# Performance work log

Measured on AMD Instinct MI355X. Metric: run time of the kernel, lower is better.

The kernel has to match this reference:

```python
import math
import jax, jax.numpy as jnp
from jax import lax

D_MODEL = 1024
BATCH = 32
SEQ = 256
DEPTH = 2
DEC_BATCH = 2
DEC_SEQ = 2048
PAST_LEN = 512

GRID_W = 64
N_AH_LAYERS = (DEPTH + 1) // 2
N_ML_LAYERS = DEPTH // 2
A_HEADS = 4
A_KV_HEADS = 2
A_GROUP = A_HEADS // A_KV_HEADS
A_HEAD_DIM = 128
A_Q = A_HEADS * A_HEAD_DIM
A_KV = A_KV_HEADS * A_HEAD_DIM
Q_BLOCK = 128
ROPE_THETA = 10000.0
HY_CH = D_MODEL // 2
HY_BANDS = 8
HY_EMB = 1 + 2 * HY_BANDS
HY_W = 64
HY_TARGET = 1e-2
HY_FAST_PCT = 0.3
HY_SLOW_PCT = 1.5
HY_MAX_DECAY = math.log(HY_TARGET) / HY_FAST_PCT
HY_MIN_DECAY = math.log(HY_TARGET) / HY_SLOW_PCT
AH_IN = A_Q + 2 * A_KV + 3 * HY_CH
AH_OUT = A_Q + HY_CH
ML_HEADS = 8
ML_HEAD_DIM = D_MODEL // ML_HEADS
ML_W = ML_HEADS * ML_HEAD_DIM
ML_IN = 4 * ML_W + 4 * ML_HEADS
ML_CHUNK = 64
D_FF = 2816
NORM_EPS = 1e-6
NEG_BIG = -1e30


def rms_norm(x, g):
    xf = x.astype(jnp.float32)
    y = xf * lax.rsqrt(jnp.mean(xf * xf, axis=-1, keepdims=True) + NORM_EPS)
    return (y * g.astype(jnp.float32)).astype(x.dtype)


def modulate(x, g, shift, scale):
    return rms_norm(x, g) * (1.0 + scale) + shift


def dwconv3(x, w, b):
    L = x.shape[1]
    xp = jnp.pad(x, ((0, 0), (1, 1), (0, 0)))
    return xp[:, :L] * w[0] + xp[:, 1:L + 1] * w[1] + xp[:, 2:] * w[2] + b


def axial_rope(L):
    rows = L // GRID_W
    row = jnp.repeat(jnp.arange(rows, dtype=jnp.float32), GRID_W)
    col = jnp.tile(jnp.arange(GRID_W, dtype=jnp.float32), rows)
    n_freq = A_HEAD_DIM // 4
    inv = ROPE_THETA ** (-jnp.arange(n_freq, dtype=jnp.float32) / n_freq)
    ang = jnp.concatenate([row[:, None] * inv, col[:, None] * inv], axis=-1)
    return jnp.cos(ang), jnp.sin(ang)


def apply_rope(x, cos, sin):
    half = x.shape[-1] // 2
    xf = x.astype(jnp.float32)
    x1, x2 = xf[..., :half], xf[..., half:]
    c, s = cos[None, :, None, :], sin[None, :, None, :]
    return jnp.concatenate([x1 * c - x2 * s, x1 * s + x2 * c], axis=-1).astype(x.dtype)


def block_attention(q, k, v):
    B, Lq = q.shape[0], q.shape[1]
    nb = Lq // Q_BLOCK
    qb = q.astype(jnp.float32).reshape(B, nb, Q_BLOCK, A_KV_HEADS, A_GROUP, A_HEAD_DIM)
    qb = jnp.moveaxis(qb, 1, 0)
    kf, vf = k.astype(jnp.float32), v.astype(jnp.float32)
    scale = A_HEAD_DIM ** -0.5

    def one_block(qi):
        s = jnp.einsum('bqkgd,bskd->bkgqs', qi, kf) * scale
        p = jax.nn.softmax(s, axis=-1)
        return jnp.einsum('bkgqs,bskd->bqkgd', p, vf)

    o = lax.map(one_block, qb)
    return jnp.moveaxis(o, 0, 1).reshape(B, Lq, A_Q).astype(q.dtype)


def hyena_filters(L, w1, b1, w2, b2, w3, b3, sin_freq):
    t = jnp.linspace(0.0, 1.0, L, dtype=jnp.float32)
    bands = jnp.arange(1, HY_BANDS + 1, dtype=jnp.float32)
    ang = 2.0 * jnp.pi * t[:, None] * bands
    z = jnp.concatenate([t[:, None], jnp.cos(ang), jnp.sin(ang)], axis=-1)
    h = jnp.sin(sin_freq[0] * (z @ w1 + b1))
    h = jnp.sin(sin_freq[1] * (h @ w2 + b2))
    filt = (h @ w3 + b3).astype(jnp.float32)
    deltas = jnp.abs(jnp.linspace(HY_MIN_DECAY, HY_MAX_DECAY, HY_CH, dtype=jnp.float32))
    window = jnp.exp(-t[:, None] * deltas)
    filt = filt.reshape(L, 2, HY_CH) * window[:, None, :]
    return filt[:, 0], filt[:, 1]


def long_conv(v, h):
    L = v.shape[1]
    n = 2 * L
    V = jnp.fft.rfft(v, n=n, axis=1)
    Hf = jnp.fft.rfft(h, n=n, axis=0)
    return jnp.fft.irfft(V * Hf[None], n=n, axis=1)[:, :L]


def hyena_mixer(u, conv_w, conv_b, w1, b1, w2, b2, w3, b3, sin_freq, skip):
    L = u.shape[1]
    uc = dwconv3(u, conv_w, conv_b)
    x0, x1, v = uc[..., :HY_CH], uc[..., HY_CH:2 * HY_CH], uc[..., 2 * HY_CH:]
    v = (v * x1).astype(jnp.float32)
    h_f, h_b = hyena_filters(L, w1, b1, w2, b2, w3, b3, sin_freq)
    y = long_conv(v, h_f) + jnp.flip(long_conv(jnp.flip(v, axis=1), h_b), axis=1) + skip * v
    return (y * x0).astype(u.dtype)


def attn_hyena_mixer(x, lat, w_in, w_out, q_norm, k_norm, hy):
    B, L, _ = x.shape
    proj = x @ w_in
    q = rms_norm(proj[..., :A_Q].reshape(B, L, A_HEADS, A_HEAD_DIM), q_norm)
    k = rms_norm(proj[..., A_Q:A_Q + A_KV].reshape(B, L, A_KV_HEADS, A_HEAD_DIM), k_norm)
    v = proj[..., A_Q + A_KV:A_Q + 2 * A_KV].reshape(B, L, A_KV_HEADS, A_HEAD_DIM)
    u = proj[..., A_Q + 2 * A_KV:]
    if lat is None:
        k_all, v_all = k, v
    else:
        (cos, sin), ctx_k, ctx_v = lat
        q = apply_rope(q, cos, sin)
        k_all = jnp.concatenate([apply_rope(k, cos, sin), ctx_k.astype(k.dtype)], axis=1)
        v_all = jnp.concatenate([v, ctx_v.astype(v.dtype)], axis=1)
    attn = block_attention(q, k_all, v_all)
    hyo = hyena_mixer(u, *hy)
    out = jnp.concatenate([attn, hyo], axis=-1) @ w_out
    return out, k, v


def mlstm_chunked(q, k, v, ig, fg, C0, n0, m0):
    B, H, L, dh = q.shape
    nc = L // ML_CHUNK

    def chunks(a):
        return jnp.moveaxis(a.reshape(B, H, nc, ML_CHUNK, *a.shape[3:]), 2, 0)

    lower = jnp.tril(jnp.ones((ML_CHUNK, ML_CHUNK), dtype=bool))

    def step(carry, inp):
        C, n, m = carry
        qc, kc, vc, ic, lfc = inp
        b = jnp.cumsum(lfc, axis=-1)
        dmat = jnp.where(lower, b[..., :, None] - b[..., None, :] + ic[..., None, :], NEG_BIG)
        inter = b + m[..., None]
        mt = jnp.maximum(inter, jnp.max(dmat, axis=-1))
        w_intra = jnp.exp(dmat - mt[..., None])
        w_inter = jnp.exp(inter - mt)
        s = jnp.einsum('bhtd,bhsd->bhts', qc, kc) * w_intra
        num = w_inter[..., None] * jnp.einsum('bhvk,bhtk->bhtv', C, qc) + jnp.einsum('bhts,bhsv->bhtv', s, vc)
        den = w_inter * jnp.einsum('bhk,bhtk->bht', n, qc) + jnp.sum(s, axis=-1)
        h = num / jnp.maximum(jnp.abs(den), jnp.exp(-mt))[..., None]
        m_new = mt[..., -1]
        w_state = jnp.exp(b[..., -1] + m - m_new)
        w_tok = jnp.exp(b[..., -1:] - b + ic - m_new[..., None])
        C_new = w_state[..., None, None] * C + jnp.einsum('bhs,bhsv,bhsk->bhvk', w_tok, vc, kc)
        n_new = w_state[..., None] * n + jnp.einsum('bhs,bhsk->bhk', w_tok, kc)
        return (C_new, n_new, m_new), h

    (C, n, m), h = lax.scan(step, (C0, n0, m0),
                            (chunks(q), chunks(k), chunks(v), chunks(ig), chunks(jax.nn.log_sigmoid(fg))))
    h = jnp.moveaxis(h, 0, 2).reshape(B, H, L, dh)
    return h, (C, n, m)


def mlstm_mixer(x, C0, n0, m0, w_in, b_gates, conv_w, conv_b, head_norm, w_out):
    B, L, _ = x.shape
    proj = x @ w_in
    qk = jax.nn.silu(dwconv3(proj[..., :2 * ML_W], conv_w, conv_b))
    v = proj[..., 2 * ML_W:3 * ML_W]
    o = proj[..., 3 * ML_W:4 * ML_W]
    gates = (proj[..., 4 * ML_W:] + b_gates).astype(jnp.float32)
    gates = gates.reshape(B, L, 4, ML_HEADS).transpose(2, 0, 3, 1)

    def heads(a):
        return a.reshape(B, L, ML_HEADS, ML_HEAD_DIM).transpose(0, 2, 1, 3).astype(jnp.float32)

    q = heads(qk[..., :ML_W])
    k = heads(qk[..., ML_W:]) * (ML_HEAD_DIM ** -0.5)
    vh = heads(v)
    C0, n0, m0 = C0.astype(jnp.float32), n0.astype(jnp.float32), m0.astype(jnp.float32)
    h_f, (Cf, nf, mf) = mlstm_chunked(q, k, vh, gates[0], gates[2], C0[:, 0], n0[:, 0], m0[:, 0])

    def rev(a):
        return jnp.flip(a, axis=2)

    h_b, (Cb, nb, mb) = mlstm_chunked(rev(q), rev(k), rev(vh), rev(gates[1]), rev(gates[3]),
                                      C0[:, 1], n0[:, 1], m0[:, 1])
    h = (h_f + rev(h_b)).transpose(0, 2, 1, 3)
    h = rms_norm(h, head_norm.reshape(ML_HEADS, ML_HEAD_DIM)).reshape(B, L, ML_W).astype(x.dtype)
    out = (h * jax.nn.sigmoid(o)) @ w_out
    state = (jnp.stack([Cf, Cb], axis=1), jnp.stack([nf, nb], axis=1), jnp.stack([mf, mb], axis=1))
    return out, state


def conv_ffn(x, w_up, conv_w, conv_b, w_down):
    h = dwconv3(x @ w_up, conv_w, conv_b)
    return (jax.nn.gelu(h[..., :D_FF], approximate=False) * h[..., D_FF:]) @ w_down


def setup_inputs(seed: int = 0) -> dict:
    key = jax.random.key(seed)
    keys = iter(jax.random.split(key, 64))

    def nrm(shape, scale):
        return scale * jax.random.normal(next(keys), shape, jnp.float32)

    def gain(shape):
        return 1.0 + nrm(shape, 0.05)

    LA, LM = N_AH_LAYERS, N_ML_LAYERS
    inp = {}
    inp['x_prompt'] = nrm((BATCH, SEQ, D_MODEL), 1.0)
    inp['x_sample'] = nrm((DEC_BATCH, DEC_SEQ, D_MODEL), 1.0)
    inp['cache_attn_k'] = nrm((DEC_BATCH, LA, PAST_LEN, A_KV_HEADS, A_HEAD_DIM), 1.0)
    inp['cache_attn_v'] = nrm((DEC_BATCH, LA, PAST_LEN, A_KV_HEADS, A_HEAD_DIM), 1.0)
    inp['state_mlstm_C'] = nrm((DEC_BATCH, LM, 2, ML_HEADS, ML_HEAD_DIM, ML_HEAD_DIM), 0.3)
    inp['state_mlstm_n'] = nrm((DEC_BATCH, LM, 2, ML_HEADS, ML_HEAD_DIM), 0.3)
    inp['state_mlstm_m'] = jax.random.uniform(next(keys), (DEC_BATCH, LM, 2, ML_HEADS), jnp.float32, 0.0, 3.0)
    inp['c'] = nrm((DEC_BATCH, D_MODEL), 1.0)
    inp['c_ctx'] = nrm((D_MODEL,), 1.0)
    inp['w_mod'] = nrm((DEPTH, D_MODEL, 6 * D_MODEL), 0.5 * D_MODEL ** -0.5)
    inp['b_mod'] = nrm((DEPTH, 6 * D_MODEL), 0.1)
    inp['norm_mix_pre'] = gain((DEPTH, D_MODEL))
    inp['norm_mix_post'] = gain((DEPTH, D_MODEL))
    inp['norm_ffn_pre'] = gain((DEPTH, D_MODEL))
    inp['norm_ffn_post'] = gain((DEPTH, D_MODEL))
# ... rest of the reference not shown
```

## Files before the change

### kernel.hip

```cpp
#include <hip/hip_runtime.h>
#include <hip/hip_cooperative_groups.h>
#include <cstdio>
#include <cstdint>
namespace cg = cooperative_groups;

typedef unsigned short bf16_t;
typedef short bf16x8 __attribute__((ext_vector_type(8)));
typedef short s16x4 __attribute__((ext_vector_type(4)));
typedef float f32x4 __attribute__((ext_vector_type(4)));
typedef float f32x8 __attribute__((ext_vector_type(8)));
typedef float f32x16 __attribute__((ext_vector_type(16)));
typedef unsigned u32x4 __attribute__((ext_vector_type(4)));
typedef unsigned u32x2 __attribute__((ext_vector_type(2)));

constexpr int T_TOK = 12288, TPR = 8192;
constexpr int LDS_BYTES = 131072;
constexpr int NPH = 21;

constexpr size_t OFF_WIN0 = 0, OFF_WOUT0 = 5242880, OFF_WUP0 = 7340032, OFF_WUP1 = 18874368, OFF_WDN0 = 30408704,
                 OFF_WDN1 = 36175872, OFF_WIN1 = 41943040, OFF_WOUT1 = 50855936, OFF_MOD = 52953088, OFF_P = 53100544,
                 OFF_G = 191512576, WS_END = 260718592;
constexpr size_t P_QA = 62914560, P_KA = 75497472, P_VA = 82313216, P_X0 = 89128960;
constexpr size_t P_GT = 100663296, P_A2 = 102236160;
constexpr size_t G_VV = 25165824, G_HB = 25165824;
constexpr size_t O_K = 12582912, O_V = 14680064, O_C = 16777216, O_N = 25165824, O_M = 25231360;

struct Params { const float* in[39]; float* out; char* ws; };

typedef __bf16 nbf16x2 __attribute__((ext_vector_type(2)));
typedef float nf32x2 __attribute__((ext_vector_type(2)));
__device__ __forceinline__ unsigned cvtpk(float lo, float hi) {
  nf32x2 v = {lo, hi};
  nbf16x2 b = __builtin_convertvector(v, nbf16x2);
  return __builtin_bit_cast(unsigned, b);
}
__device__ __forceinline__ bf16_t f2bf(float f) { return (bf16_t)(cvtpk(f, 0.f) & 0xffffu); }
__device__ __forceinline__ float bf2f(bf16_t h) { return __uint_as_float(((unsigned)h) << 16); }
__device__ __forceinline__ float bflo(unsigned w) { return __uint_as_float(w << 16); }
__device__ __forceinline__ float bfhi(unsigned w) { return __uint_as_float(w & 0xffff0000u); }
__device__ __forceinline__ float wave_sum(float v) {
#pragma unroll
  for (int o = 32; o > 0; o >>= 1) v += __shfl_xor(v, o);
  return v;
}
__device__ __forceinline__ int llane() { int l; asm volatile("v_mbcnt_lo_u32_b32 %0, -1, 0\n\tv_mbcnt_hi_u32_b32 %0, -1, %0" : "=v"(l)); return l; }
__device__ __forceinline__ int ltid(int wv) { return (wv << 6) | llane(); }
__device__ __forceinline__ int opq() { int z; asm volatile("s_mov_b32 %0, 0" : "=s"(z)); return z; }
__device__ __forceinline__ float silu_f(float x) { return x / (1.f + __expf(-x)); }
__device__ __forceinline__ int crow(int r, int hi) { return (r & 3) + 8 * (r >> 2) + 4 * hi; }
__device__ __forceinline__ void unpack8(u32x4 w, float* f) {
  f[0] = bflo(w[0]); f[1] = bfhi(w[0]); f[2] = bflo(w[1]); f[3] = bfhi(w[1]);
  f[4] = bflo(w[2]); f[5] = bfhi(w[2]); f[6] = bflo(w[3]); f[7] = bfhi(w[3]);
}
__device__ __forceinline__ u32x4 pack8(const float* f) {
  u32x4 w = {cvtpk(f[0], f[1]), cvtpk(f[2], f[3]), cvtpk(f[4], f[5]), cvtpk(f[6], f[7])}; return w;
}

__device__ __forceinline__ void conv_w(const int wv, const float* __restrict__ W, bf16_t* __restrict__ Wt, int K, int N, int NP) {
  const int tidx = ltid(wv);
  extern __shared__ __attribute__((aligned(16))) char shm_raw[];
  float* tl = (float*)shm_raw;
  const int tid = tidx;
  const int ntn = NP / 64, ntiles = (K / 64) * ntn;
  for (int tile = blockIdx.x; tile < ntiles; tile += gridDim.x) {
    const int k0 = (tile / ntn) * 64, n0 = (tile % ntn) * 64;
    __syncthreads();
#pragma unroll
    for (int i = 0; i < 2; ++i) {
      int kr = (tid >> 4) + 32 * i, nc = (tid & 15) * 4;
      float4 v = make_float4(0.f, 0.f, 0.f, 0.f);
      if (n0 + nc < N) v = *(const float4*)(W + (long)(k0 + kr) * N + n0 + nc);
      float* d = tl + kr * 65 + nc; d[0] = v.x; d[1] = v.y; d[2] = v.z; d[3] = v.w;
    }
    __syncthreads();
    {
      int n = tid >> 3, kg = (tid & 7) * 8;
      u32x4 w;
      w[0] = cvtpk(tl[(kg + 0) * 65 + n], tl[(kg + 1) * 65 + n]);
      w[1] = cvtpk(tl[(kg + 2) * 65 + n], tl[(kg + 3) * 65 + n]);
      w[2] = cvtpk(tl[(kg + 4) * 65 + n], tl[(kg + 5) * 65 + n]);
      w[3] = cvtpk(tl[(kg + 6) * 65 + n], tl[(kg + 7) * 65 + n]);
      *(u32x4*)(Wt + (long)(n0 + n) * K + k0 + kg) = w;
    }
  }
  __syncthreads();
}

__device__ __forceinline__ void mod_phase(const int wv, const Params& p, const int zq, float* modv) {
  const int tidx = ltid(wv);
  extern __shared__ __attribute__((aligned(16))) char shm_raw[];
  float* red = (float*)shm_raw;
  const int tid = tidx;
  const float* cvec = p.in[zq + 7]; const float* cctx = p.in[zq + 8]; const float* bmod = p.in[zq + 10];
  for (int item = blockIdx.x; item < 192; item += gridDim.x) {
    const int l = item / 96, cb = (item % 96) * 64;
    const float* W = p.in[zq + 9] + (long)l * 1024 * 6144;
    const int cl = tid & 15, kg = tid >> 4;
    float a0[4] = {0, 0, 0, 0}, a1[4] = {0, 0, 0, 0}, a2[4] = {0, 0, 0, 0};
#pragma unroll 4
    for (int i = 0; i < 32; ++i) {
      int k = kg + 32 * i;
      float4 w = *(const float4*)(W + (long)k * 6144 + cb + cl * 4);
      float s0 = silu_f(cctx[k]), s1 = silu_f(cvec[k]), s2 = silu_f(cvec[1024 + k]);
      a0[0] += s0 * w.x; a0[1] += s0 * w.y; a0[2] += s0 * w.z; a0[3] += s0 * w.w;
      a1[0] += s1 * w.x; a1[1] += s1 * w.y; a1[2] += s1 * w.z; a1[3] += s1 * w.w;
      a2[0] += s2 * w.x; a2[1] += s2 * w.y; a2[2] += s2 * w.z; a2[3] += s2 * w.w;
    }
    __syncthreads();
#pragma unroll
    for (int j = 0; j < 4; ++j) {
      red[kg * 192 + 0 * 64 + cl * 4 + j] = a0[j];
      red[kg * 192 + 1 * 64 + cl * 4 + j] = a1[j];
      red[kg * 192 + 2 * 64 + cl * 4 + j] = a2[j];
    }
    __syncthreads();
    if (tid < 192) {
      float s = 0.f;
#pragma unroll 8
      for (int q = 0; q < 32; ++q) s += red[q * 192 + tid];
      int g = tid / 64, col = cb + (tid % 64);
      modv[(l * 3 + g) * 6144 + col] = s + bmod[l * 6144 + col];
    }
  }
  __syncthreads();
}

__device__ __forceinline__ void filt_phase(const int wv, const Params& p, const int zq, float* F256, float* F2048) {
  const int tidx = ltid(wv);
  extern __shared__ __attribute__((aligned(16))) char shm_raw[];
  float* z = (float*)shm_raw; float* h1 = z + 32; float* h2 = h1 + 64;
  const int tid = tidx;
  const float *w1 = p.in[zq + 25], *b1 = p.in[zq + 26], *w2 = p.in[zq + 27], *b2 = p.in[zq + 28], *w3 = p.in[zq + 29], *b3 = p.in[zq + 30], *sf = p.in[zq + 31], *skip = p.in[zq + 32];
  const float DMAX = -15.350567286626973f, DMIN = -3.0701134573253946f;
  for (int item = blockIdx.x; item < 2304; item += gridDim.x) {
    const int L = item < 256 ? 256 : 2048; const int i = item < 256 ? item : item - 256;
    float* F = item < 256 ? F256 : F2048;
    const float t = (float)i / (float)(L - 1);
    __syncthreads();
    if (tid < 17) {
      float v;
      if (tid == 0) v = t;
      else if (tid <= 8) v = cosf(6.283185307179586f * t * (float)tid);
      else v = sinf(6.283185307179586f * t * (float)(tid - 8));
      z[tid] = v;
    }
    __syncthreads();
    if (tid < 64) { float s = b1[tid];
#pragma unroll 1
      for (int j = 0; j < 17; ++j) s += z[j] * w1[j * 64 + tid]; h1[tid] = sinf(sf[tid] * s); }
    __syncthreads();
    if (tid < 64) { float s = b2[tid];
#pragma unroll 8
      for (int j = 0; j < 64; ++j) s += h1[j] * w2[j * 64 + tid]; h2[tid] = sinf(sf[64 + tid] * s); }
    __syncthreads();
    {
      const int ch = tid; float sfw = b3[ch], sbw = b3[512 + ch];
#pragma unroll 8
      for (int j = 0; j < 64; ++j) { float hh = h2[j]; sfw += hh * w3[j * 1024 + ch]; sbw += hh * w3[j * 1024 + 512 + ch]; }
      float delta = fabsf(DMIN + (DMAX - DMIN) * ((float)ch / 511.f));
      float win = expf(-t * delta); sfw *= win; sbw *= win;
      if (i == 0) F[(long)(L - 1) * 512 + ch] = sfw + sbw + skip[ch];
      else { F[(long)(L - 1 + i) * 512 + ch] = sfw; F[(long)(L - 1 - i) * 512 + ch] = sbw; }
    }
  }
  __syncthreads();
}

template <bool FROM_IN, bool HAS_R, bool HAS_A>
__device__ __forceinline__ void row_phase(const int wv, const Params& p, const int zq, const float* __restrict__ R, const float* __restrict__ postg,
                                          const float* __restrict__ modg, int gate_m, float* X,
                                          const float* __restrict__ preg, const float* __restrict__ mods, int shift_m, bf16_t* __restrict__ A) {
  const int tidx = ltid(wv);
  const int wid = wv, lane = tidx & 63;
  for (int row = blockIdx.x * 8 + wid; row < T_TOK; row += gridDim.x * 8) {
    const int g = row < TPR ? 0 : 1 + (row - TPR) / 2048;
    const float* mg = modg + g * 6144;
    const float* ms = mods + g * 6144;
    const float* xin = FROM_IN ? (row < TPR ? p.in[zq + 0] + (long)row * 1024 : p.in[zq + 1] + (long)(row - TPR) * 1024) : (const float*)X + (long)row * 1024;
    float4 x[4];
#pragma unroll
    for (int j = 0; j < 4; ++j) x[j] = *(const float4*)(xin + j * 256 + lane * 4);
    if (HAS_R) {
      float4 r[4]; float ss = 0.f;
#pragma unroll
      for (int j = 0; j < 4; ++j) { r[j] = *(const float4*)(R + (long)row * 1024 + j * 256 + lane * 4); ss += r[j].x * r[j].x + r[j].y * r[j].y + r[j].z * r[j].z + r[j].w * r[j].w; }
      ss = wave_sum(ss); const float rs = rsqrtf(ss * (1.f / 1024.f) + 1e-6f);
#pragma unroll
      for (int j = 0; j < 4; ++j) {
        float4 pg = *(const float4*)(postg + j * 256 + lane * 4);
        float4 gt = *(const float4*)(mg + gate_m * 1024 + j * 256 + lane * 4);
        x[j].x += gt.x * (r[j].x * rs * pg.x); x[j].y += gt.y * (r[j].y * rs * pg.y);
        x[j].z += gt.z * (r[j].z * rs * pg.z); x[j].w += gt.w * (r[j].w * rs * pg.w);
        *(float4*)(X + (long)row * 1024 + j * 256 + lane * 4) = x[j];
      }
    }
    if (HAS_A) {
      float ss = 0.f;
#pragma unroll
      for (int j = 0; j < 4; ++j) ss += x[j].x * x[j].x + x[j].y * x[j].y + x[j].z * x[j].z + x[j].w * x[j].w;
      ss = wave_sum(ss); const float rs = rsqrtf(ss * (1.f / 1024.f) + 1e-6f);
#pragma unroll
// ... 331 lines not shown
  SBAR(); qkt(pB0, pB1, (bf16_t*)((char*)K_lds + SHM_K), qr, r32, hi);
  finishSM(pA0, pA1, alA, l_reg, pa0, pa1, pa2, pa3); SBAR();
  pv_d0(o, vb0, pa0, pa1, pa2, pa3); partialSM(pB0, pB1, m_reg, mnB, alB);
  __syncthreads(); RESC(alB);
  finishSM(pB0, pB1, alB, l_reg, pa0, pa1, pa2, pa3); SBAR();
  pv_d0(o, vb0 + (int)SHM_V, pa0, pa1, pa2, pa3);
  if (hi == 0) li_l[r32] = l_reg; asm volatile("s_waitcnt lgkmcnt(0)" ::: "memory");
  float rli[16];
#pragma unroll
  for (int r = 0; r < 16; ++r) rli[r] = __builtin_amdgcn_rcpf(li_l[crow(r, hi)]);
  bf16_t* Ow = Ob + (long)(wid * QBLK) * LDO;
#pragma unroll
  for (int r = 0; r < 16; ++r) { int orow = crow(r, hi);
#pragma unroll
    for (int d0 = 0; d0 < 4; ++d0) Ow[(long)orow * LDO + d0 * 32 + r32] = f2bf(o[d0][r] * rli[r]); }
#undef SLOADA
#undef SLOADB
#undef SWRITEA
#undef SWRITEB
#undef SWAIT
#undef RESC
}

__device__ __forceinline__ void hyena_item(const float* __restrict__ F, const float* __restrict__ VV, const bf16_t* __restrict__ X0,
                                           bf16_t* __restrict__ AO, long rowbase, int L, int c, int t0) {
  float y[16], ring[16];
#pragma unroll
  for (int i = 0; i < 16; ++i) { y[i] = 0.f; ring[i] = F[(long)(t0 + i + L - 1) * 512 + c]; }
  const float* vp = VV + rowbase * 512 + c;
  const float* fp = F + (long)(t0 + L - 2) * 512 + c;
  for (int s0 = 0; s0 < L; s0 += 16) {
#pragma unroll
    for (int j = 0; j < 16; ++j) {
      const float vs = vp[(long)(s0 + j) * 512];
      const float nf = fp[-(long)(s0 + j) * 512];
#pragma unroll
      for (int i = 0; i < 16; ++i) y[i] += ring[(i - j) & 15] * vs;
      ring[(15 - j) & 15] = nf;
    }
  }
#pragma unroll
  for (int i = 0; i < 16; ++i) {
    long row = rowbase + t0 + i;
    AO[row * 1024 + 512 + c] = f2bf(y[i] * bf2f(X0[row * 512 + c]));
  }
}

__device__ __forceinline__ void mix0_phase(const int wv, const Params& p, const int zq, const bf16_t* QA, const bf16_t* KA, const bf16_t* VA, const float* VV,
                                           const bf16_t* X0, const float* F256, const float* F2048, bf16_t* AO) {
  extern __shared__ __attribute__((aligned(16))) char shm_raw[];
#ifndef NO_ATTN
  for (int it = blockIdx.x; it < 192; it += gridDim.x) {
    long rowb, krow; int h, seqk;
    if (it < 64) { const int qb = it % 8, b = it / 32; h = (it / 8) % 4; rowb = 8192 + (long)b * 2048 + qb * 256; krow = 8192 + (long)b * 2560; seqk = 2560; }
    else { const int j = it - 64; const int b = j / 4; h = j % 4; rowb = (long)b * 256; krow = rowb; seqk = 256; }
    __syncthreads();
    attn_dense_body(wv, QA + rowb * 512 + h * 128, KA + krow * 256 + (h >> 1) * 128, VA + krow * 256 + (h >> 1) * 128, AO + rowb * 1024 + h * 128, seqk, shm_raw);
  }
#endif
#ifndef NO_HYENA
  const int lane = llane(); const int wid = wv;
  {
    const int G = gridDim.x;
    for (int it = (blockIdx.x + G - 64) % G; it < 256; it += G) {
      const int b = it / 128, cgp = (it / 16) % 8, tg = it % 16;
      hyena_item(F2048, VV, X0, AO, 8192 + (long)b * 2048, 2048, cgp * 64 + lane, tg * 128 + wid * 16);
    }
    const int nl = G > 64 ? G - 64 : G, l0 = G > 64 ? (int)blockIdx.x - 64 : (int)blockIdx.x;
    if (l0 >= 0)
      for (int j = l0; j < 512; j += nl) {
        const int b = j / 16, cgp = (j / 2) % 8, tg = j % 2;
        hyena_item(F256, VV, X0, AO, (long)b * 256, 256, cgp * 64 + lane, tg * 128 + wid * 16);
      }
  }
#endif
  __syncthreads();
}

__device__ __forceinline__ float erf_as(float x) {
  const float ax = fabsf(x);
  const float t = __builtin_amdgcn_rcpf(fmaf(0.3275911f, ax, 1.f));
  float p = fmaf(1.061405429f, t, -1.453152027f);
  p = fmaf(p, t, 1.421413741f); p = fmaf(p, t, -0.284496736f); p = fmaf(p, t, 0.254829592f);
  const float r = 1.f - p * t * __expf(-ax * ax);
  return copysignf(r, x);
}
__device__ __forceinline__ float gelu_f(float x) { return 0.5f * x * (1.f + erf_as(x * 0.70710678118654752f)); }
__device__ __forceinline__ void ffn_act_phase(const int wv, const bf16_t* __restrict__ P, const float* __restrict__ cw, const float* __restrict__ cb, bf16_t* __restrict__ G) {
  const int tidx = ltid(wv);
  const int tid = tidx;
  if (tid >= 352) return;
  const int c8 = tid * 8;
  float w1[3][8], w2[3][8], b1[8], b2[8];
#pragma unroll
  for (int e = 0; e < 8; ++e) {
#pragma unroll
    for (int k = 0; k < 3; ++k) { w1[k][e] = cw[k * 5632 + c8 + e]; w2[k][e] = cw[k * 5632 + 2816 + c8 + e]; }
    b1[e] = cb[c8 + e]; b2[e] = cb[2816 + c8 + e];
  }
  for (int item = blockIdx.x; item < T_TOK / 16; item += gridDim.x) {
    const int r0 = item * 16;
    const int L = r0 < TPR ? 256 : 2048;
    const int tl0 = r0 < TPR ? r0 % 256 : (r0 - TPR) % 2048;
    float am[8], a0[8], ap[8], gm[8], g0[8], gp[8];
    const u32x4 z4 = {0u, 0u, 0u, 0u};
    {
      const bf16_t* b = P + (long)r0 * 5632 + c8;
      u32x4 x = (tl0 > 0) ? *(const u32x4*)(b - 5632) : z4; unpack8(x, am);
      x = (tl0 > 0) ? *(const u32x4*)(b - 5632 + 2816) : z4; unpack8(x, gm);
      x = *(const u32x4*)(b); unpack8(x, a0);
      x = *(const u32x4*)(b + 2816); unpack8(x, g0);
    }
    for (int r = 0; r < 16; ++r) {
      const bf16_t* b = P + (long)(r0 + r) * 5632 + c8;
      const bool vn = (tl0 + r) < L - 1;
      u32x4 x = vn ? *(const u32x4*)(b + 5632) : z4; unpack8(x, ap);
      x = vn ? *(const u32x4*)(b + 5632 + 2816) : z4; unpack8(x, gp);
      float o[8];
#pragma unroll
      for (int e = 0; e < 8; ++e) {
        float h1 = w1[0][e] * am[e] + w1[1][e] * a0[e] + w1[2][e] * ap[e] + b1[e];
        float h2 = w2[0][e] * gm[e] + w2[1][e] * g0[e] + w2[2][e] * gp[e] + b2[e];
        o[e] = gelu_f(h1) * h2;
        am[e] = a0[e]; a0[e] = ap[e]; gm[e] = g0[e]; g0[e] = gp[e];
      }
      *(u32x4*)(G + (long)(r0 + r) * 2816 + c8) = pack8(o);
    }
  }
}

template <int K>
__device__ __forceinline__ f32x16 mma_nt(const bf16_t* A, int lda, const bf16_t* B, int ldb, f32x16 acc, int r32, int hi) {
  bf16x8 a[K / 16], b[K / 16];
#pragma unroll
  for (int k0 = 0; k0 < K / 16; ++k0) {
    a[k0] = *reinterpret_cast<const bf16x8*>(A + r32 * lda + k0 * 16 + 8 * hi);
    b[k0] = *reinterpret_cast<const bf16x8*>(B + r32 * ldb + k0 * 16 + 8 * hi);
  }
#pragma unroll
  for (int k0 = 0; k0 < K / 16; ++k0) acc = __builtin_amdgcn_mfma_f32_32x32x16_bf16(a[k0], b[k0], acc, 0, 0, 0);
  return acc;
}

__device__ __forceinline__ void mlstm_phase(const int wv, const Params& p, const int zq, const bf16_t* __restrict__ P1, const float* __restrict__ GT,
                                            bf16_t* __restrict__ HF, bf16_t* __restrict__ HB) {
  const int tidx = ltid(wv);
  extern __shared__ __attribute__((aligned(16))) char shm_raw[];
  bf16_t* Qs = (bf16_t*)shm_raw;
  bf16_t* Ks = Qs + 64 * 136;
  bf16_t* KwT = Ks + 64 * 136;
  bf16_t* VsT = KwT + 128 * 72;
  bf16_t* Wb = VsT + 128 * 72;
  bf16_t* Cb = Wb + 64 * 72;
  float* av = (float*)(Cb + 128 * 136);
  float* Mv = av + 64; float* bv = Mv + 64; float* sclv = bv + 64; float* wintv = sclv + 64; float* nvec = wintv + 64; float* scal = nvec + 128;
  float* cwl = scal + 8;
  const int tid = tidx, wid = wv, lane = tid & 63, r32 = lane & 31, hi = lane >> 5;
  const float* cw = p.in[zq + 35]; const float* cbias = p.in[zq + 36]; const float* bg = p.in[zq + 34];
  for (int u = blockIdx.x; u < 544; u += gridDim.x) {
    int seq, h, dir;
    if (u < 32) { seq = 32 + u / 16; h = (u / 2) % 8; dir = u % 2; } else { int j = u - 32; seq = j / 16; h = (j / 2) % 8; dir = j % 2; }
    const int L = seq < 32 ? 256 : 2048;
    const long rowbase = seq < 32 ? (long)seq * 256 : 8192 + (long)(seq - 32) * 2048;
    __syncthreads();
    f32x16 cacc[2]; float m = 0.f;
    const int vb2 = wid >> 1;
    if (seq >= 32) {
      const int b = seq - 32;
      const float* Cin = p.in[zq + 4] + (long)((b * 2 + dir) * 8 + h) * 16384;
#pragma unroll
      for (int i = 0; i < 2; ++i) { const int kb = (wid & 1) * 2 + i;
#pragma unroll
        for (int r = 0; r < 16; ++r) cacc[i][r] = Cin[(vb2 * 32 + crow(r, hi)) * 128 + kb * 32 + r32]; }
      if (tid < 128) nvec[tid] = p.in[zq + 5][((b * 2 + dir) * 8 + h) * 128 + tid];
      m = p.in[zq + 6][(b * 2 + dir) * 8 + h];
    } else {
#pragma unroll
      for (int i = 0; i < 2; ++i)
#pragma unroll
        for (int r = 0; r < 16; ++r) cacc[i][r] = 0.f;
      if (tid < 128) nvec[tid] = 0.f;
    }
#pragma unroll
    for (int i = 0; i < 2; ++i) { const int kb = (wid & 1) * 2 + i;
#pragma unroll
      for (int r = 0; r < 16; ++r) Cb[(vb2 * 32 + crow(r, hi)) * 136 + kb * 32 + r32] = f2bf(cacc[i][r]); }
    if (tid < 256) {
      const int col = (tid < 128) ? (h * 128 + tid) : (1024 + h * 128 + (tid - 128));
      cwl[tid] = cw[col]; cwl[256 + tid] = cw[2048 + col]; cwl[512 + tid] = cw[4096 + col]; cwl[768 + tid] = cbias[col];
    }
    const float bgi = bg[dir * 8 + h], bgf = bg[16 + dir * 8 + h];
    __syncthreads();
    const int nch = L / 64;
    for (int ch = 0; ch < nch; ++ch) {
      float kf[16];
      {
        const int r = lane, c16 = wv * 16;
        const int tcr = ch * 64 + r;
        const int posr = dir ? (L - 1 - tcr) : tcr;
        const bf16_t* rowp = P1 + (rowbase + posr) * 4096 + h * 128 + c16;
        const u32x4 z4 = {0u, 0u, 0u, 0u};
        const bool hm = posr > 0, hp = posr < L - 1;
#pragma unroll
        for (int hf = 0; hf < 2; ++hf) {
          float um[8], u0[8], up[8], qf[8];
          { u32x4 wm = hm ? *(const u32x4*)(rowp - 4096 + hf * 8) : z4;
            u32x4 w0 = *(const u32x4*)(rowp + hf * 8);
            u32x4 wp = hp ? *(const u32x4*)(rowp + 4096 + hf * 8) : z4;
            unpack8(wm, um); unpack8(w0, u0); unpack8(wp, up);
#pragma unroll
            for (int e = 0; e < 8; ++e) { const int c = c16 + hf * 8 + e;
              qf[e] = silu_f(cwl[c] * um[e] + cwl[256 + c] * u0[e] + cwl[512 + c] * up[e] + cwl[768 + c]); }
            *(u32x4*)(Qs + r * 136 + c16 + hf * 8) = pack8(qf); }
          { u32x4 wm = hm ? *(const u32x4*)(rowp - 4096 + 1024 + hf * 8) : z4;
            u32x4 w0 = *(const u32x4*)(rowp + 1024 + hf * 8);
            u32x4 wp = hp ? *(const u32x4*)(rowp + 4096 + 1024 + hf * 8) : z4;
            unpack8(wm, um); unpack8(w0, u0); unpack8(wp, up);
#pragma unroll
            for (int e = 0; e < 8; ++e) { const int c = 128 + c16 + hf * 8 + e;
              qf[e] = 0.088388347648318440f * silu_f(cwl[c] * um[e] + cwl[256 + c] * u0[e] + cwl[512 + c] * up[e] + cwl[768 + c]);
              kf[hf * 8 + e] = qf[e]; }
            *(u32x4*)(Ks + r * 136 + c16 + hf * 8) = pack8(qf); }
          { u32x4 wv4 = *(const u32x4*)(rowp + 2048 + hf * 8);
            bf16_t* vd = VsT + (c16 + hf * 8) * 72 + r;
            vd[0 * 72] = (bf16_t)(wv4[0] & 0xffff); vd[1 * 72] = (bf16_t)(wv4[0] >> 16);
            vd[2 * 72] = (bf16_t)(wv4[1] & 0xffff); vd[3 * 72] = (bf16_t)(wv4[1] >> 16);
            vd[4 * 72] = (bf16_t)(wv4[2] & 0xffff); vd[5 * 72] = (bf16_t)(wv4[2] >> 16);
            vd[6 * 72] = (bf16_t)(wv4[3] & 0xffff); vd[7 * 72] = (bf16_t)(wv4[3] >> 16); }
        }
      }
      if (wid == 0) {
        const int tc = ch * 64 + lane; const int pos = dir ? (L - 1 - tc) : tc;
        const float* gr = GT + (rowbase + pos) * 32;
        const float ic = gr[dir * 8 + h] + bgi;
        const float fp = gr[16 + dir * 8 + h] + bgf;
        const float lf = fminf(fp, 0.f) - log1pf(expf(-fabsf(fp)));
        float bc = lf;
#pragma unroll
        for (int off = 1; off < 64; off <<= 1) { float t = __shfl_up(bc, off); if (lane >= off) bc += t; }
        const float a = ic - bc;
        float pm = a;
#pragma unroll
        for (int off = 1; off < 64; off <<= 1) { float t = __shfl_up(pm, off); if (lane >= off) pm = fmaxf(pm, t); }
        const float M = fmaxf(m, pm);
        av[lane] = a; Mv[lane] = M; bv[lane] = bc;
        if (lane == 63) { scal[0] = M; scal[1] = bc; }
      }
      __syncthreads();
      const float M63 = scal[0], b63 = scal[1];
      const float m_new = b63 + M63;
      const float w_state = __expf(m - M63);
      {
        const float wt = __expf(av[lane] - M63);
        bf16_t* kd = KwT + (wv * 16) * 72 + lane;
#pragma unroll
        for (int e = 0; e < 16; ++e) kd[e * 72] = f2bf(kf[e] * wt);
      }
      __syncthreads();
      const int tb = wid & 1, vb = wid >> 1;
      if (wid < 4) {
        const int sb = wid >> 1;
        f32x16 s = {};
        if (sb <= tb) s = mma_nt<128>(Qs + tb * 32 * 136, 136, Ks + sb * 32 * 136, 136, s, r32, hi);
        const int sc = sb * 32 + r32; const float as = av[sc];
#pragma unroll
        for (int r = 0; r < 16; ++r) {
          const int t = tb * 32 + crow(r, hi);
          float w = (sc <= t) ? s[r] * __expf(as - Mv[t]) : 0.f;
          Wb[t * 72 + sc] = f2bf(w);
        }
      }
      f32x16 inter = {};
      inter = mma_nt<128>(Qs + tb * 32 * 136, 136, Cb + vb * 32 * 136, 136, inter, r32, hi);
      __syncthreads();
      {
        const int t = tid >> 3, part = tid & 7;
        float wsum[8]; unpack8(*(const u32x4*)(Wb + t * 72 + part * 8), wsum);
        float dw = 0.f;
#pragma unroll
        for (int e = 0; e < 8; ++e) dw += wsum[e];
        float q0[8], q1[8]; unpack8(*(const u32x4*)(Qs + t * 136 + part * 16), q0); unpack8(*(const u32x4*)(Qs + t * 136 + part * 16 + 8), q1);
        float dq = 0.f;
#pragma unroll
        for (int e = 0; e < 8; ++e) dq += q0[e] * nvec[part * 16 + e] + q1[e] * nvec[part * 16 + 8 + e];
        dw += __shfl_xor(dw, 1); dw += __shfl_xor(dw, 2); dw += __shfl_xor(dw, 4);
        dq += __shfl_xor(dq, 1); dq += __shfl_xor(dq, 2); dq += __shfl_xor(dq, 4);
        if (part == 0) {
          const float Mt = Mv[t];
          const float wint = __expf(m - Mt);
          const float den = wint * dq + dw;
          const float mt = bv[t] + Mt;
          sclv[t] = 1.f / fmaxf(fabsf(den), __expf(-mt));
          wintv[t] = wint;
        }
      }
      __syncthreads();
      {
        f32x16 num;
#pragma unroll
        for (int r = 0; r < 16; ++r) num[r] = inter[r] * wintv[tb * 32 + crow(r, hi)];
        num = mma_nt<64>(Wb + tb * 32 * 72, 72, VsT + vb * 32 * 72, 72, num, r32, hi);
        bf16_t* Hout = dir ? HB : HF;
#pragma unroll
        for (int r = 0; r < 16; ++r) {
          const int t = tb * 32 + crow(r, hi);
          const int tc = ch * 64 + t; const int pos = dir ? (L - 1 - tc) : tc;
          Hout[(rowbase + pos) * 1024 + h * 128 + vb * 32 + r32] = f2bf(num[r] * sclv[t]);
        }
      }
#pragma unroll
      for (int i = 0; i < 2; ++i) {
        const int kb = (wid & 1) * 2 + i;
#pragma unroll
        for (int r = 0; r < 16; ++r) cacc[i][r] *= w_state;
        cacc[i] = mma_nt<64>(VsT + vb2 * 32 * 72, 72, KwT + kb * 32 * 72, 72, cacc[i], r32, hi);
#pragma unroll
        for (int r = 0; r < 16; ++r) Cb[(vb2 * 32 + crow(r, hi)) * 136 + kb * 32 + r32] = f2bf(cacc[i][r]);
      }
      if (tid < 128) {
        float s = 0.f;
#pragma unroll
        for (int q = 0; q < 8; ++q) { float f[8]; unpack8(*(const u32x4*)(KwT + tid * 72 + q * 8), f);
#pragma unroll
          for (int e = 0; e < 8; ++e) s += f[e]; }
        nvec[tid] = w_state * nvec[tid] + s;
      }
      m = m_new;
      __syncthreads();
    }
    if (seq < 32) {
      float* Co = p.out + O_C + (long)((seq * 2 + dir) * 8 + h) * 16384;
#pragma unroll
      for (int i = 0; i < 2; ++i) { const int kb = (wid & 1) * 2 + i;
#pragma unroll
        for (int r = 0; r < 16; ++r) Co[(vb2 * 32 + crow(r, hi)) * 128 + kb * 32 + r32] = cacc[i][r]; }
      if (tid < 128) p.out[O_N + ((seq * 2 + dir) * 8 + h) * 128 + tid] = nvec[tid];
      if (tid == 0) p.out[O_M + (seq * 2 + dir) * 8 + h] = m;
    }
  }
  __syncthreads();
}

__device__ __forceinline__ void mlstm_post(const int wv, const Params& p, const int zq, const bf16_t* __restrict__ HF, const bf16_t* __restrict__ HB,
                                           const bf16_t* __restrict__ P1, bf16_t* __restrict__ A) {
  const int tidx = ltid(wv);
  const int wid = wv, lane = tidx & 63;
  const float* hn = p.in[zq + 37];
  for (int row = blockIdx.x * 8 + wid; row < T_TOK; row += gridDim.x * 8) {
    float hv[16], t0[8], t1[8];
    unpack8(*(const u32x4*)(HF + (long)row * 1024 + lane * 16), hv); unpack8(*(const u32x4*)(HF + (long)row * 1024 + lane * 16 + 8), hv + 8);
    unpack8(*(const u32x4*)(HB + (long)row * 1024 + lane * 16), t0); unpack8(*(const u32x4*)(HB + (long)row * 1024 + lane * 16 + 8), t1);
    float ss = 0.f;
#pragma unroll
    for (int e = 0; e < 8; ++e) { hv[e] += t0[e]; hv[8 + e] += t1[e]; }
#pragma unroll
    for (int e = 0; e < 16; ++e) ss += hv[e] * hv[e];
    ss += __shfl_xor(ss, 1); ss += __shfl_xor(ss, 2); ss += __shfl_xor(ss, 4);
    const float rs = rsqrtf(ss * (1.f / 128.f) + 1e-6f);
    float ov[16];
    unpack8(*(const u32x4*)(P1 + (long)row * 4096 + 3072 + lane * 16), ov); unpack8(*(const u32x4*)(P1 + (long)row * 4096 + 3072 + lane * 16 + 8), ov + 8);
    float y[16];
#pragma unroll
    for (int e = 0; e < 16; ++e) y[e] = hv[e] * rs * hn[lane * 16 + e] * (1.f / (1.f + __expf(-ov[e])));
    *(u32x4*)(A + (long)row * 1024 + lane * 16) = pack8(y);
    *(u32x4*)(A + (long)row * 1024 + lane * 16 + 8) = pack8(y + 8);
  }
}

__device__ __forceinline__ void gsync(const int wv, unsigned* bar, const unsigned k) {
  const int tidx = ltid(wv);
  asm volatile("s_waitcnt vmcnt(0)" ::: "memory");
  __syncthreads();
  if (tidx == 0) {
    __builtin_amdgcn_fence(__ATOMIC_RELEASE, "agent");
    asm volatile("s_waitcnt vmcnt(0)" ::: "memory");
    const unsigned g = blockIdx.x & 7u;
    const unsigned ng = (gridDim.x + 7u - g) >> 3;
    const unsigned ngroups = gridDim.x < 8u ? gridDim.x : 8u;
    const unsigned old = __hip_atomic_fetch_add(bar + g * 32, 1u, __ATOMIC_RELAXED, __HIP_MEMORY_SCOPE_AGENT);
    if (old + 1u == k * ng) {
      const unsigned o2 = __hip_atomic_fetch_add(bar + 256, 1u, __ATOMIC_RELAXED, __HIP_MEMORY_SCOPE_AGENT);
      if (o2 + 1u == k * ngroups) {
#pragma unroll
        for (int q = 0; q < 8; ++q) __hip_atomic_store(bar + 512 + q * 32, k, __ATOMIC_RELAXED, __HIP_MEMORY_SCOPE_AGENT);
      }
    }
    while (__hip_atomic_load(bar + 512 + g * 32, __ATOMIC_RELAXED, __HIP_MEMORY_SCOPE_AGENT) < k) __builtin_amdgcn_s_sleep(4);
    __builtin_amdgcn_fence(__ATOMIC_ACQUIRE, "agent");
    asm volatile("s_waitcnt vmcnt(0)" ::: "memory");
  }
  __syncthreads();
}

__global__ void __launch_bounds__(512) mega(Params p, int ph_lo, int ph_hi) {
  const int wv = __builtin_amdgcn_readfirstlane(threadIdx.x >> 6);
  if (ph_hi < 0) { cg::this_grid().sync(); }
  unsigned* bar = (unsigned*)(p.ws + WS_END);
  char* ws = p.ws;
  bf16_t* Wt_in0 = (bf16_t*)(ws + OFF_WIN0); bf16_t* Wt_out0 = (bf16_t*)(ws + OFF_WOUT0);
  bf16_t* Wt_up0 = (bf16_t*)(ws + OFF_WUP0); bf16_t* Wt_up1 = (bf16_t*)(ws + OFF_WUP1);
  bf16_t* Wt_dn0 = (bf16_t*)(ws + OFF_WDN0); bf16_t* Wt_dn1 = (bf16_t*)(ws + OFF_WDN1);
  bf16_t* Wt_in1 = (bf16_t*)(ws + OFF_WIN1); bf16_t* Wt_out1 = (bf16_t*)(ws + OFF_WOUT1);
  float* modv = (float*)(ws + OFF_MOD);
  char* Pr = ws + OFF_P; char* Gr = ws + OFF_G;
  bf16_t* Pb = (bf16_t*)Pr; float* R = (float*)Pr;
  bf16_t* QA = (bf16_t*)(Pr + P_QA); bf16_t* KA = (bf16_t*)(Pr + P_KA); bf16_t* VA = (bf16_t*)(Pr + P_VA); bf16_t* X0 = (bf16_t*)(Pr + P_X0);
  float* GT = (float*)(Pr + P_GT); bf16_t* A2 = (bf16_t*)(Pr + P_A2);
  bf16_t* A = (bf16_t*)Gr; bf16_t* Gb = (bf16_t*)Gr; float* VV = (float*)(Gr + G_VV);
  bf16_t* HF = (bf16_t*)Gr; bf16_t* HB = (bf16_t*)(Gr + G_HB);
  float* X = p.out;
  float* F256 = p.out + O_C + 512; float* F2048 = p.out + O_C + 512 * 512 + 512;
  const float* mod0 = modv; const float* mod1 = modv + 3 * 6144;
  unsigned bk = 0;
#define PH(i, ...) if (ph_lo <= (i) && (i) < ph_hi) { const int zq = opq(); __VA_ARGS__; if ((i) + 1 < ph_hi) gsync(wv, bar, ++bk); }
  PH(0, {
    conv_w(wv, p.in[zq + 19], Wt_in0, 1024, 2560, 2560);
    conv_w(wv, p.in[zq + 20], Wt_out0, 1024, 1024, 1024);
    conv_w(wv, p.in[zq + 15], Wt_up0, 1024, 5632, 5632);
    conv_w(wv, p.in[zq + 15] + (long)1024 * 5632, Wt_up1, 1024, 5632, 5632);
    conv_w(wv, p.in[zq + 18], Wt_dn0, 2816, 1024, 1024);
    conv_w(wv, p.in[zq + 18] + (long)2816 * 1024, Wt_dn1, 2816, 1024, 1024);
    conv_w(wv, p.in[zq + 33], Wt_in1, 1024, 4128, 4352);
    conv_w(wv, p.in[zq + 38], Wt_out1, 1024, 1024, 1024);
    mod_phase(wv, p, zq, modv);
    filt_phase(wv, p, zq, F256, F2048);
  })
  PH(1, (row_phase<true, false, true>(wv, p, zq, nullptr, nullptr, mod0, 0, nullptr, p.in[zq + 11], mod0, 0, A)))
  PH(2, (gemm_phase<0, 2560>(wv, A, Wt_in0, 2560, 1024, Pb, nullptr)))
  PH(3, post_inproj0(wv, p, zq, Pb, QA, KA, VA, VV, X0))
  PH(4, mix0_phase(wv, p, zq, QA, KA, VA, VV, X0, F256, F2048, A))
  PH(5, (gemm_phase<1, 1024>(wv, A, Wt_out0, 1024, 1024, R, nullptr)))
  PH(6, (row_phase<true, true, true>(wv, p, zq, R, p.in[zq + 12], mod0, 2, X, p.in[zq + 13], mod0, 3, A)))
  PH(7, (gemm_phase<0, 5632>(wv, A, Wt_up0, 5632, 1024, Pb, nullptr)))
  PH(8, ffn_act_phase(wv, Pb, p.in[zq + 16], p.in[zq + 17], Gb))
  PH(9, (gemm_phase<1, 1024>(wv, Gb, Wt_dn0, 1024, 2816, R, nullptr)))
  PH(10, (row_phase<false, true, true>(wv, p, zq, R, p.in[zq + 14], mod0, 5, X, p.in[zq + 11] + 1024, mod1, 0, A)))
  PH(11, (gemm_phase<2, 4096>(wv, A, Wt_in1, 4352, 1024, Pb, GT)))
  PH(13, mlstm_phase(wv, p, zq, Pb, GT, HF, HB))
  PH(14, mlstm_post(wv, p, zq, HF, HB, Pb, A2))
  PH(15, (gemm_phase<1, 1024>(wv, A2, Wt_out1, 1024, 1024, R, nullptr)))
  PH(16, (row_phase<false, true, true>(wv, p, zq, R, p.in[zq + 12] + 1024, mod1, 2, X, p.in[zq + 13] + 1024, mod1, 3, A)))
  PH(17, (gemm_phase<0, 5632>(wv, A, Wt_up1, 5632, 1024, Pb, nullptr)))
  PH(18, ffn_act_phase(wv, Pb, p.in[zq + 16] + 3 * 5632, p.in[zq + 17] + 5632, Gb))
  PH(19, (gemm_phase<1, 1024>(wv, Gb, Wt_dn1, 1024, 2816, R, nullptr)))
  PH(20, (row_phase<false, true, false>(wv, p, zq, R, p.in[zq + 14] + 1024, mod1, 5, X, nullptr, mod1, 0, nullptr)))
#undef PH
}

extern "C" void kernel_launch(void* const* d_in, const int* in_sizes, int n_in, void* d_out, int out_size, void* d_ws, size_t ws_size,
                              hipStream_t stream) {
  static int grid_blocks = 0;
  if (!grid_blocks) {
    if (ws_size < WS_END + 4096) fprintf(stderr, "kernel_launch: workspace too small: %zu < %zu\n", ws_size, (size_t)WS_END);
    hipFuncSetAttribute((const void*)mega, hipFuncAttributeMaxDynamicSharedMemorySize, LDS_BYTES);
    int dev = 0, cus = 0, per = 0;
    hipGetDevice(&dev);
    hipDeviceGetAttribute(&cus, hipDeviceAttributeMultiprocessorCount, dev);
    hipOccupancyMaxActiveBlocksPerMultiprocessor(&per, mega, 512, LDS_BYTES);
    if (per < 1) { fprintf(stderr, "kernel_launch: occupancy query returned %d\n", per); per = 1; }
    grid_blocks = cus;
  }
  Params p{};
  for (int i = 0; i < 39; ++i) p.in[i] = (const float*)d_in[i];
  p.out = (float*)d_out; p.ws = (char*)d_ws;
  int lo = 0, hi = NPH;
  (void)hipMemsetAsync((char*)d_ws + WS_END, 0, 4096, stream);
  void* args[] = {&p, &lo, &hi};
  hipError_t e = hipLaunchCooperativeKernel((void*)mega, dim3(grid_blocks), dim3(512), args, LDS_BYTES, stream);
  if (e != hipSuccess) fprintf(stderr, "cooperative launch failed: %s (grid %d)\n", hipGetErrorString(e), grid_blocks);
}
```

Baseline: 1.965 ms.

## Prefetch next mLSTM chunk into registers and double-buffer gate scans

Within the mLSTM chunk loop, the raw q/k/v rows and gate values for chunk ch+1 are now loaded into registers while chunk ch is processed. The gate prefix scans move to wave 7 and are computed one chunk ahead into a double-buffered LDS region, so the serial shuffle scan is overlapped with the MFMA work instead of preceding it. Several smaller changes ride along: silu uses a hardware reciprocal, the gate log1p uses fast intrinsics, and the K=128 MFMA calls are split into two K=64 halves to lower register pressure. The register prefetch adds VGPR pressure and could reduce occupancy, and the fast-math intrinsics slightly change numerics.

```diff
diff --git a/kernel.hip b/kernel.hip
--- a/kernel.hip
+++ b/kernel.hip
@@ -46,7 +46,7 @@
 __device__ __forceinline__ int llane() { int l; asm volatile("v_mbcnt_lo_u32_b32 %0, -1, 0\n\tv_mbcnt_hi_u32_b32 %0, -1, %0" : "=v"(l)); return l; }
 __device__ __forceinline__ int ltid(int wv) { return (wv << 6) | llane(); }
 __device__ __forceinline__ int opq() { int z; asm volatile("s_mov_b32 %0, 0" : "=s"(z)); return z; }
-__device__ __forceinline__ float silu_f(float x) { return x / (1.f + __expf(-x)); }
+__device__ __forceinline__ float silu_f(float x) { return x * __builtin_amdgcn_rcpf(1.f + __expf(-x)); }
 __device__ __forceinline__ int crow(int r, int hi) { return (r & 3) + 8 * (r >> 2) + 4 * hi; }
 __device__ __forceinline__ void unpack8(u32x4 w, float* f) {
   f[0] = bflo(w[0]); f[1] = bfhi(w[0]); f[2] = bflo(w[1]); f[3] = bfhi(w[1]);
@@ -684,9 +684,9 @@
   bf16_t* VsT = KwT + 128 * 72;
   bf16_t* Wb = VsT + 128 * 72;
   bf16_t* Cb = Wb + 64 * 72;
-  float* av = (float*)(Cb + 128 * 136);
-  float* Mv = av + 64; float* bv = Mv + 64; float* sclv = bv + 64; float* wintv = sclv + 64; float* nvec = wintv + 64; float* scal = nvec + 128;
-  float* cwl = scal + 8;
+  float* gbuf = (float*)(Cb + 128 * 136);
+  float* sclv = gbuf + 400; float* wintv = sclv + 64; float* nvec = wintv + 64;
+  float* cwl = nvec + 128;
   const int tid = tidx, wid = wv, lane = tid & 63, r32 = lane & 31, hi = lane >> 5;
   const float* cw = p.in[zq + 35]; const float* cbias = p.in[zq + 36]; const float* bg = p.in[zq + 34];
   for (int u = blockIdx.x; u < 544; u += gridDim.x) {
@@ -724,36 +724,50 @@
     const float bgi = bg[dir * 8 + h], bgf = bg[16 + dir * 8 + h];
     __syncthreads();
     const int nch = L / 64;
+    u32x4 rq[2][3], rk[2][3], rv[2]; float g_i = 0.f, g_f = 0.f;
+#define ML_LOADRAW(chn) do { \
+      const int tcr_ = (chn) * 64 + lane; const int posr_ = dir ? (L - 1 - tcr_) : tcr_; \
+      const bf16_t* rp_ = P1 + (rowbase + posr_) * 4096 + h * 128 + wv * 16; \
+      const bool hm_ = posr_ > 0, hp_ = posr_ < L - 1; const u32x4 z4_ = {0u, 0u, 0u, 0u}; \
+      _Pragma("unroll") for (int hf = 0; hf < 2; ++hf) { \
+        rq[hf][0] = hm_ ? *(const u32x4*)(rp_ - 4096 + hf * 8) : z4_; rq[hf][1] = *(const u32x4*)(rp_ + hf * 8); \
+        rq[hf][2] = hp_ ? *(const u32x4*)(rp_ + 4096 + hf * 8) : z4_; \
+        rk[hf][0] = hm_ ? *(const u32x4*)(rp_ - 4096 + 1024 + hf * 8) : z4_; rk[hf][1] = *(const u32x4*)(rp_ + 1024 + hf * 8); \
+        rk[hf][2] = hp_ ? *(const u32x4*)(rp_ + 4096 + 1024 + hf * 8) : z4_; \
+        rv[hf] = *(const u32x4*)(rp_ + 2048 + hf * 8); } \
+      if (wid == 7) { const float* gr_ = GT + (rowbase + posr_) * 32; g_i = gr_[dir * 8 + h]; g_f = gr_[16 + dir * 8 + h]; } \
+    } while (0)
+#define ML_GATES(setp, mval) do { float* av_ = gbuf + (setp) * 200; float* Mv_ = av_ + 64; float* bv_ = Mv_ + 64; float* scal_ = bv_ + 64; \
+      const float ic_ = g_i + bgi; const float fp_ = g_f + bgf; \
+      const float lf_ = fminf(fp_, 0.f) - __logf(1.f + __expf(-fabsf(fp_))); \
+      float bc_ = lf_; \
+      _Pragma("unroll") for (int off = 1; off < 64; off <<= 1) { float t_ = __shfl_up(bc_, off); if (lane >= off) bc_ += t_; } \
+      const float a_ = ic_ - bc_; float pm_ = a_; \
+      _Pragma("unroll") for (int off = 1; off < 64; off <<= 1) { float t_ = __shfl_up(pm_, off); if (lane >= off) pm_ = fmaxf(pm_, t_); } \
+      const float M_ = fmaxf((mval), pm_); \
+      av_[lane] = a_; Mv_[lane] = M_; bv_[lane] = bc_; if (lane == 63) { scal_[0] = M_; scal_[1] = bc_; } } while (0)
+    ML_LOADRAW(0);
+    if (wid == 7) ML_GATES(0, m);
     for (int ch = 0; ch < nch; ++ch) {
+      float* av = gbuf + (ch & 1) * 200; float* Mv = av + 64; float* bv = Mv + 64; float* scal = bv + 64;
       float kf[16];
       {
         const int r = lane, c16 = wv * 16;
-        const int tcr = ch * 64 + r;
-        const int posr = dir ? (L - 1 - tcr) : tcr;
-        const bf16_t* rowp = P1 + (rowbase + posr) * 4096 + h * 128 + c16;
-        const u32x4 z4 = {0u, 0u, 0u, 0u};
-        const bool hm = posr > 0, hp = posr < L - 1;
 #pragma unroll
         for (int hf = 0; hf < 2; ++hf) {
           float um[8], u0[8], up[8], qf[8];
-          { u32x4 wm = hm ? *(const u32x4*)(rowp - 4096 + hf * 8) : z4;
-            u32x4 w0 = *(const u32x4*)(rowp + hf * 8);
-            u32x4 wp = hp ? *(const u32x4*)(rowp + 4096 + hf * 8) : z4;
-            unpack8(wm, um); unpack8(w0, u0); unpack8(wp, up);
+          { unpack8(rq[hf][0], um); unpack8(rq[hf][1], u0); unpack8(rq[hf][2], up);
 #pragma unroll
             for (int e = 0; e < 8; ++e) { const int c = c16 + hf * 8 + e;
               qf[e] = silu_f(cwl[c] * um[e] + cwl[256 + c] * u0[e] + cwl[512 + c] * up[e] + cwl[768 + c]); }
             *(u32x4*)(Qs + r * 136 + c16 + hf * 8) = pack8(qf); }
-          { u32x4 wm = hm ? *(const u32x4*)(rowp - 4096 + 1024 + hf * 8) : z4;
-            u32x4 w0 = *(const u32x4*)(rowp + 1024 + hf * 8);
-            u32x4 wp = hp ? *(const u32x4*)(rowp + 4096 + 1024 + hf * 8) : z4;
-            unpack8(wm, um); unpack8(w0, u0); unpack8(wp, up);
+          { unpack8(rk[hf][0], um); unpack8(rk[hf][1], u0); unpack8(rk[hf][2], up);
 #pragma unroll
             for (int e = 0; e < 8; ++e) { const int c = 128 + c16 + hf * 8 + e;
               qf[e] = 0.088388347648318440f * silu_f(cwl[c] * um[e] + cwl[256 + c] * u0[e] + cwl[512 + c] * up[e] + cwl[768 + c]);
               kf[hf * 8 + e] = qf[e]; }
             *(u32x4*)(Ks + r * 136 + c16 + hf * 8) = pack8(qf); }
-          { u32x4 wv4 = *(const u32x4*)(rowp + 2048 + hf * 8);
+          { const u32x4 wv4 = rv[hf];
             bf16_t* vd = VsT + (c16 + hf * 8) * 72 + r;
             vd[0 * 72] = (bf16_t)(wv4[0] & 0xffff); vd[1 * 72] = (bf16_t)(wv4[0] >> 16);
             vd[2 * 72] = (bf16_t)(wv4[1] & 0xffff); vd[3 * 72] = (bf16_t)(wv4[1] >> 16);
@@ -761,23 +775,7 @@
             vd[6 * 72] = (bf16_t)(wv4[3] & 0xffff); vd[7 * 72] = (bf16_t)(wv4[3] >> 16); }
         }
       }
-      if (wid == 0) {
-        const int tc = ch * 64 + lane; const int pos = dir ? (L - 1 - tc) : tc;
-        const float* gr = GT + (rowbase + pos) * 32;
-        const float ic = gr[dir * 8 + h] + bgi;
-        const float fp = gr[16 + dir * 8 + h] + bgf;
-        const float lf = fminf(fp, 0.f) - log1pf(expf(-fabsf(fp)));
-        float bc = lf;
-#pragma unroll
-        for (int off = 1; off < 64; off <<= 1) { float t = __shfl_up(bc, off); if (lane >= off) bc += t; }
-        const float a = ic - bc;
-        float pm = a;
-#pragma unroll
-        for (int off = 1; off < 64; off <<= 1) { float t = __shfl_up(pm, off); if (lane >= off) pm = fmaxf(pm, t); }
-        const float M = fmaxf(m, pm);
-        av[lane] = a; Mv[lane] = M; bv[lane] = bc;
-        if (lane == 63) { scal[0] = M; scal[1] = bc; }
-      }
+      if (ch + 1 < nch) ML_LOADRAW(ch + 1);
       __syncthreads();
       const float M63 = scal[0], b63 = scal[1];
       const float m_new = b63 + M63;
@@ -789,11 +787,12 @@
         for (int e = 0; e < 16; ++e) kd[e * 72] = f2bf(kf[e] * wt);
       }
       __syncthreads();
+      if (wid == 7 && ch + 1 < nch) ML_GATES((ch + 1) & 1, m_new);
       const int tb = wid & 1, vb = wid >> 1;
       if (wid < 4) {
         const int sb = wid >> 1;
         f32x16 s = {};
-        if (sb <= tb) s = mma_nt<128>(Qs + tb * 32 * 136, 136, Ks + sb * 32 * 136, 136, s, r32, hi);
+        if (sb <= tb) { s = mma_nt<64>(Qs + tb * 32 * 136, 136, Ks + sb * 32 * 136, 136, s, r32, hi); s = mma_nt<64>(Qs + tb * 32 * 136 + 64, 136, Ks + sb * 32 * 136 + 64, 136, s, r32, hi); }
         const int sc = sb * 32 + r32; const float as = av[sc];
 #pragma unroll
         for (int r = 0; r < 16; ++r) {
@@ -803,7 +802,7 @@
         }
       }
       f32x16 inter = {};
-      inter = mma_nt<128>(Qs + tb * 32 * 136, 136, Cb + vb * 32 * 136, 136, inter, r32, hi);
+      inter = mma_nt<64>(Qs + tb * 32 * 136, 136, Cb + vb * 32 * 136, 136, inter, r32, hi); inter = mma_nt<64>(Qs + tb * 32 * 136 + 64, 136, Cb + vb * 32 * 136 + 64, 136, inter, r32, hi);
       __syncthreads();
       {
         const int t = tid >> 3, part = tid & 7;
@@ -873,6 +872,8 @@
   __syncthreads();
 }
 
+#undef ML_LOADRAW
+#undef ML_GATES
 __device__ __forceinline__ void mlstm_post(const int wv, const Params& p, const int zq, const bf16_t* __restrict__ HF, const bf16_t* __restrict__ HB,
                                            const bf16_t* __restrict__ P1, bf16_t* __restrict__ A) {
   const int tidx = ltid(wv);
```

After: 1.901 ms. -3.2%, faster.
